# Kernel tuning notes

Hardware: AMD Instinct MI355X
Metric: run time of the kernel (lower is better)

Reference implementation:

```python
import math
import jax, jax.numpy as jnp
from jax import lax

D_MODEL = 1024
BATCH = 2
SEQ = 8192
DEPTH = 1
DEC_BATCH = 32
DEC_SEQ = 1
PAST_LEN = 16384

HEAD_DIM = 64
HEADS_PER_GROUP = 4
ATTN_GROUPS = ((128, 1), (512, 4), (2048, 16))
N_ATTN_GROUPS = len(ATTN_GROUPS)
ATTN_WIDTH = N_ATTN_GROUPS * HEADS_PER_GROUP * HEAD_DIM
ATTN_OUT_WIDTH = HEADS_PER_GROUP * HEAD_DIM
SSM_CH_PER_GROUP = 16
SSM_STATE = 64
SSM_WIDTH = D_MODEL // 2
SSM_GROUPS = SSM_WIDTH // SSM_CH_PER_GROUP
D_FF = 2816
DT_MIN = 0.01
DT_MAX = 0.1
RMS_EPS = 1e-6
Q_BLOCK = 128
COL_Q = SSM_WIDTH
COL_K = COL_Q + ATTN_WIDTH
COL_V = COL_K + ATTN_WIDTH
COL_GATE_SSM = COL_V + ATTN_WIDTH
COL_GATE_ATTN = COL_GATE_SSM + D_MODEL
IN_WIDTH = COL_GATE_ATTN + D_MODEL


def rms_norm(x, g):
    xf = x.astype(jnp.float32)
    y = xf * lax.rsqrt(jnp.mean(xf * xf, axis=-1, keepdims=True) + RMS_EPS)
    return (y * g.astype(jnp.float32)).astype(x.dtype)


def head_rms_norm(t, g):
    tf = t.astype(jnp.float32)
    y = tf * lax.rsqrt(jnp.mean(tf * tf, axis=-1, keepdims=True) + RMS_EPS)
    return (y * g.astype(jnp.float32)[:, None, :]).astype(t.dtype)


def swiglu(x, w_gate, w_up, w_down):
    return (jax.nn.silu(x @ w_gate) * (x @ w_up)) @ w_down


def ssm_discretize(a_re, a_im, log_dt, b_re, b_im):
    f32 = jnp.float32
    a_re = a_re.astype(f32)
    a_im = a_im.astype(f32)
    dt = jnp.exp(log_dt.astype(f32))[:, None]
    mag = jnp.exp(a_re * dt)
    ab_re = mag * jnp.cos(a_im * dt)
    ab_im = mag * jnp.sin(a_im * dt)
    inv = 1.0 / (a_re * a_re + a_im * a_im)
    f_re = ((ab_re - 1.0) * a_re + ab_im * a_im) * inv
    f_im = (ab_im * a_re - (ab_re - 1.0) * a_im) * inv
    b_re = b_re.astype(f32)
    b_im = b_im.astype(f32)
    bb_re = f_re[..., None] * b_re - f_im[..., None] * b_im
    bb_im = f_re[..., None] * b_im + f_im[..., None] * b_re
    return ab_re, ab_im, bb_re, bb_im


def complex_affine_combine(e1, e2):
    a1r, a1i, b1r, b1i = e1
    a2r, a2i, b2r, b2i = e2
    return (a2r * a1r - a2i * a1i,
            a2r * a1i + a2i * a1r,
            a2r * b1r - a2i * b1i + b2r,
            a2r * b1i + a2i * b1r + b2i)


def s5_branch(u, h0_re, h0_im, a_re, a_im, log_dt, b_re, b_im, c_re, c_im, d_skip, w_glu, b_glu):
    f32 = jnp.float32
    nb, seq_len, _ = u.shape
    uf = u.astype(f32)
    ab_re, ab_im, bb_re, bb_im = ssm_discretize(a_re, a_im, log_dt, b_re, b_im)
    ug = uf.reshape(nb, seq_len, SSM_GROUPS, SSM_CH_PER_GROUP)
    x_re = jnp.einsum("blgc,gpc->blgp", ug, bb_re)
    x_im = jnp.einsum("blgc,gpc->blgp", ug, bb_im)
    h0_re = h0_re.astype(f32)
    h0_im = h0_im.astype(f32)
    x_re = x_re.at[:, 0].add(ab_re * h0_re - ab_im * h0_im)
    x_im = x_im.at[:, 0].add(ab_re * h0_im + ab_im * h0_re)
    a_re_t = jnp.broadcast_to(ab_re, x_re.shape)
    a_im_t = jnp.broadcast_to(ab_im, x_im.shape)
    _, _, s_re, s_im = lax.associative_scan(
        complex_affine_combine, (a_re_t, a_im_t, x_re, x_im), axis=1)
    y = (jnp.einsum("blgp,gcp->blgc", s_re, c_re.astype(f32))
         - jnp.einsum("blgp,gcp->blgc", s_im, c_im.astype(f32)))
    y = y.reshape(nb, seq_len, SSM_WIDTH) + d_skip.astype(f32) * uf
    y = jax.nn.gelu(y)
    y = y * jax.nn.sigmoid(y @ w_glu.astype(f32) + b_glu.astype(f32))
    return y.astype(u.dtype), s_re[:, -1], s_im[:, -1]


def dilated_group_attention(q, k_ext, v_ext, pos0, window, dilation):
    nb, lq, nh, hd = q.shape
    qb = Q_BLOCK if lq % Q_BLOCK == 0 else lq
    n_blk = lq // qb
    n_keys = window // dilation + 1
    rel = jnp.arange(qb)[:, None] + window - dilation * jnp.arange(n_keys)[None, :]
    scale = HEAD_DIM ** -0.5
    qf = q.astype(jnp.float32)

    def one_block(blk):
        start = blk * qb
        qs = lax.dynamic_slice_in_dim(qf, start, qb, axis=1)
        ks = lax.dynamic_slice_in_dim(k_ext, start, qb + window, axis=1)
        vs = lax.dynamic_slice_in_dim(v_ext, start, qb + window, axis=1)
        kg = ks[:, rel].astype(jnp.float32)
        vg = vs[:, rel].astype(jnp.float32)
        s = jnp.einsum("bqhd,bqjhd->bqhj", qs, kg) * scale
        valid = (pos0 - window + start + rel) >= 0
        s = jnp.where(valid[None, :, None, :], s, -jnp.inf)
        m = jnp.max(s, axis=-1)
        p = jnp.exp(s - m[..., None])
        den = jnp.sum(p, axis=-1)
        o = jnp.einsum("bqhj,bqjhd->bqhd", p, vg) / den[..., None]
        return o, m, den

    o, m, den = lax.map(one_block, jnp.arange(n_blk))
    o = jnp.moveaxis(o, 0, 1).reshape(nb, lq, nh, hd)
    m = jnp.moveaxis(m, 0, 1).reshape(nb, lq, nh)
    den = jnp.moveaxis(den, 0, 1).reshape(nb, lq, nh)
    return o, m, den


def dilated_attention_branch(q, k, v, kv_prev, pos0):
    nb, lq = q.shape[0], q.shape[1]
    outs, maxes, dens, new_bufs = [], [], [], []
    for g, (window, dilation) in enumerate(ATTN_GROUPS):
        prev = kv_prev[g].astype(k.dtype)
        n_prev = prev.shape[1]
        pad = jnp.zeros((nb, window - n_prev, HEADS_PER_GROUP, HEAD_DIM), k.dtype)
        kg = k[:, :, g]
        vg = v[:, :, g]
        k_ext = jnp.concatenate([pad, prev[:, :, 0], kg], axis=1)
        v_ext = jnp.concatenate([pad, prev[:, :, 1], vg], axis=1)
        o, m, den = dilated_group_attention(q[:, :, g], k_ext, v_ext, pos0, window, dilation)
        outs.append(o)
        maxes.append(m)
        dens.append(den)
        kv_all = jnp.concatenate([prev, jnp.stack([kg, vg], axis=2)], axis=1)
        keep = min(window, pos0 + lq)
        new_bufs.append(kv_all[:, kv_all.shape[1] - keep:])
    m_all = jnp.stack(maxes)
    den_all = jnp.stack(dens)
    o_all = jnp.stack(outs)
    m_top = jnp.max(m_all, axis=0)
    wts = den_all * jnp.exp(m_all - m_top[None])
    out = jnp.sum(wts[..., None] * o_all, axis=0) / jnp.sum(wts, axis=0)[..., None]
    return out.reshape(nb, lq, ATTN_OUT_WIDTH).astype(q.dtype), tuple(new_bufs)


def trunk_layer(x, pos0, h0_re, h0_im, kv_prev, w):
    nb, seq_len, _ = x.shape
    x = x + 0.5 * swiglu(rms_norm(x, w["g_ffn1"]), w["w1_gate"], w["w1_up"], w["w1_down"])
    h = rms_norm(x, w["g_mix"])
    proj = h @ w["w_in"]
    heads = (nb, seq_len, N_ATTN_GROUPS, HEADS_PER_GROUP, HEAD_DIM)
    u = proj[..., :COL_Q]
    q = head_rms_norm(proj[..., COL_Q:COL_K].reshape(heads), w["g_q"])
    k = head_rms_norm(proj[..., COL_K:COL_V].reshape(heads), w["g_k"])
    v = proj[..., COL_V:COL_GATE_SSM].reshape(heads)
    gate_ssm = jax.nn.sigmoid(proj[..., COL_GATE_SSM:COL_GATE_ATTN])
    gate_attn = jax.nn.sigmoid(proj[..., COL_GATE_ATTN:])
    y_ssm, hT_re, hT_im = s5_branch(u, h0_re, h0_im, w["ssm_a_re"], w["ssm_a_im"], w["ssm_log_dt"],
                                    w["ssm_b_re"], w["ssm_b_im"], w["ssm_c_re"], w["ssm_c_im"],
                                    w["ssm_d"], w["w_glu"], w["b_glu"])
    y_attn, kv_new = dilated_attention_branch(q, k, v, kv_prev, pos0)
    mixed = gate_ssm * (y_ssm @ w["w_ssm_proj"]) + gate_attn * (y_attn @ w["w_attn_proj"])
    x = x + mixed @ w["w_o"]
    x = x + 0.5 * swiglu(rms_norm(x, w["g_ffn2"]), w["w2_gate"], w["w2_up"], w["w2_down"])
    return x, hT_re, hT_im, kv_new


def setup_inputs(seed: int = 0) -> dict:
    key = jax.random.key(seed)
    keys = iter(jax.random.split(key, 40))
    f32 = jnp.float32

    def nrm(shape, scale=1.0):
        return jax.random.normal(next(keys), shape, f32) * scale

    def gain(shape):
        return 1.0 + nrm(shape, 0.02)

    L = DEPTH
    inp = {}
    inp["x_prompt"] = nrm((BATCH, SEQ, D_MODEL))
    inp["x_sample"] = nrm((DEC_BATCH, DEC_SEQ, D_MODEL))
    for window, _ in ATTN_GROUPS:
        inp["cache_kv_w%d" % window] = nrm(
            (L, DEC_BATCH, min(window, PAST_LEN), 2, HEADS_PER_GROUP, HEAD_DIM))
    inp["state_ssm_re"] = nrm((L, DEC_BATCH, SSM_GROUPS, SSM_STATE), 0.1)
    inp["state_ssm_im"] = nrm((L, DEC_BATCH, SSM_GROUPS, SSM_STATE), 0.1)
    inp["g_ffn1"] = gain((L, D_MODEL))
    inp["w1_gate"] = nrm((L, D_MODEL, D_FF), D_MODEL ** -0.5)
    inp["w1_up"] = nrm((L, D_MODEL, D_FF), D_MODEL ** -0.5)
    inp["w1_down"] = nrm((L, D_FF, D_MODEL), D_FF ** -0.5)
    inp["g_mix"] = gain((L, D_MODEL))
    inp["w_in"] = nrm((L, D_MODEL, IN_WIDTH), D_MODEL ** -0.5)
    inp["g_q"] = gain((L, N_ATTN_GROUPS, HEAD_DIM))
    inp["g_k"] = gain((L, N_ATTN_GROUPS, HEAD_DIM))
    inp["ssm_a_re"] = -0.5 + nrm((L, SSM_GROUPS, SSM_STATE), 0.01)
    inp["ssm_a_im"] = (jnp.pi * jnp.arange(SSM_STATE, dtype=f32)
                       + nrm((L, SSM_GROUPS, SSM_STATE), 0.01))
    inp["ssm_log_dt"] = jax.random.uniform(next(keys), (L, SSM_GROUPS), f32,
                                           math.log(DT_MIN), math.log(DT_MAX))
    inp["ssm_b_re"] = nrm((L, SSM_GROUPS, SSM_STATE, SSM_CH_PER_GROUP), (2 * SSM_CH_PER_GROUP) ** -0.5)
    inp["ssm_b_im"] = nrm((L, SSM_GROUPS, SSM_STATE, SSM_CH_PER_GROUP), (2 * SSM_CH_PER_GROUP) ** -0.5)
    inp["ssm_c_re"] = nrm((L, SSM_GROUPS, SSM_CH_PER_GROUP, SSM_STATE), SSM_STATE ** -0.5)
    inp["ssm_c_im"] = nrm((L, SSM_GROUPS, SSM_CH_PER_GROUP, SSM_STATE), SSM_STATE ** -0.5)
    inp["ssm_d"] = nrm((L, SSM_WIDTH))
    inp["w_glu"] = nrm((L, SSM_WIDTH, SSM_WIDTH), SSM_WIDTH ** -0.5)
    inp["b_glu"] = nrm((L, SSM_WIDTH), 0.02)
    inp["w_ssm_proj"] = nrm((L, SSM_WIDTH, D_MODEL), SSM_WIDTH ** -0.5)
    inp["w_attn_proj"] = nrm((L, ATTN_OUT_WIDTH, D_MODEL), ATTN_OUT_WIDTH ** -0.5)
    inp["w_o"] = nrm((L, D_MODEL, D_MODEL), D_MODEL ** -0.5)
    inp["g_ffn2"] = gain((L, D_MODEL))
    inp["w2_gate"] = nrm((L, D_MODEL, D_FF), D_MODEL ** -0.5)
    inp["w2_up"] = nrm((L, D_MODEL, D_FF), D_MODEL ** -0.5)
    inp["w2_down"] = nrm((L, D_FF, D_MODEL), D_FF ** -0.5)
    return inp


def reference(x_prompt, x_sample, cache_kv_w128, cache_kv_w512, cache_kv_w2048,
              state_ssm_re, state_ssm_im,
              g_ffn1, w1_gate, w1_up, w1_down, g_mix, w_in, g_q, g_k,
              ssm_a_re, ssm_a_im, ssm_log_dt, ssm_b_re, ssm_b_im, ssm_c_re, ssm_c_im,
              ssm_d, w_glu, b_glu, w_ssm_proj, w_attn_proj, w_o,
              g_ffn2, w2_gate, w2_up, w2_down):
    caches = (cache_kv_w128, cache_kv_w512, cache_kv_w2048)
    nb_p = x_prompt.shape[0]
    y_p = x_prompt
    y_s = x_sample
    p_kv = ([], [], [])
    s_kv = ([], [], [])
    p_re, p_im, s_re, s_im = [], [], [], []
    for layer in range(DEPTH):
# ... rest of the reference not shown
```

## Files before the change

### kernel.hip

```cpp
#include <hip/hip_runtime.h>
#include <hip/hip_cooperative_groups.h>
#include <cstdio>
#include <cstdint>
namespace cg = cooperative_groups;
namespace pg8 {
#define PG8_LAS __attribute__((address_space(3)))
typedef unsigned short bf16_t;
typedef short bf16x8 __attribute__((ext_vector_type(8)));
typedef float f32x4 __attribute__((ext_vector_type(4)));
typedef unsigned u32x4 __attribute__((ext_vector_type(4)));
constexpr int BM = 256, BK = 64, HALF = 128, HTB = HALF * BK * 2  , STAGE_BYTES = 8 * HTB, NXCD = 8, WGM = 8;

__host__ __device__ __forceinline__ int lds_byte(int r, int c) { const int st = (r >> 4) * 2 + (c >> 5), rr = r & 15, cc = c & 31, ob = rr * 64 + cc * 2; return st * 1024 + (ob ^ (((ob >> 9) & 1) << 5)); }
__host__ __device__ __forceinline__ void stage_rc(int b, int& R, int& C) { const int st = b / 1024, sb = b % 1024, swz = sb ^ (((sb >> 9) & 1) << 5); R = (st >> 1) * 16 + swz / 64; C = (st & 1) * 32 + (swz % 64) / 2; }
__host__ __device__ __forceinline__ int perm32(int rho) { const int n = rho >> 4, i = rho & 15; return 8 * (i >> 2) + 4 * n + (i & 3); }

struct Unit { int pm, pn; };
struct Gemm { const bf16_t* A; const bf16_t* Bt; int M, N, K; };

struct StaticOrder {
    int nM, nN, nwg, G, c;
    __host__ __device__ void init(int M, int N, int G_, int c_) { nM = M / BM; nN = N / BM; nwg = nM * nN; G = G_; c = c_; }
    __host__ __device__ bool next(int i, Unit& u) const {
        const long L = (long)i * G + c; if (L >= nwg) return false;
// ... 178 lines not shown
DI float rstd16(const float* sq, int row) { return rsqrtf(sq[row] * (1.f / 1024.f) + EPS); }
DI int l2p(int c) { return (c & ~255) | (((c >> 5) & 1) << 7) | (((c >> 6) & 3) << 5) | (c & 31); }
#define LDS_WAIT() asm volatile("s_waitcnt lgkmcnt(0)" ::: "memory")
#define SCHED_FENCE() __builtin_amdgcn_sched_barrier(0)


typedef __attribute__((address_space(1))) unsigned gu32;
#define XB_TMO      128
#define XB_XCNT(j)  (256  + 64 * (j))
#define XB_XSUB(j)  (1280 + 64 * (j))
#define XB_XGEN(j)  (2304 + 64 * (j))
#define XB_TOP      3328
#define XB_TOPGEN   3392
#define XCD_BAR_WORDS 3456
#define XB_SPIN_CAP (1u << 18)

__device__ __forceinline__ unsigned xb_ld(unsigned* p)              { return __hip_atomic_load(p, __ATOMIC_RELAXED, __HIP_MEMORY_SCOPE_AGENT); }
__device__ __forceinline__ unsigned xb_add(unsigned* p, unsigned v) { return __hip_atomic_fetch_add(p, v, __ATOMIC_RELAXED, __HIP_MEMORY_SCOPE_AGENT); }
__device__ __forceinline__ unsigned xb_xcc_id() { return (unsigned)__builtin_amdgcn_s_getreg((3 << 11) | 20) & 0xFu; }
#define XB_SPIN(cond, bar) do { unsigned _sp = 0; while (cond) { __builtin_amdgcn_s_sleep(1); \
    if ((++_sp & 255u) == 0u) { if (xb_ld(&(bar)[XB_TMO])) break; if (_sp > XB_SPIN_CAP) { atomicAdd(&(bar)[XB_TMO], 1u); break; } } } } while (0)

struct XcdBarrier {
    unsigned* bar; unsigned x;
    volatile LAS unsigned* st;
};

__device__ __forceinline__ XcdBarrier xcd_barrier_post(unsigned* bar, volatile LAS unsigned* st) {
    XcdBarrier b; b.bar = bar; b.x = xb_xcc_id(); b.st = st;
    if (threadIdx.x == 0) (void)xb_add(&bar[XB_XCNT(b.x)], 1u);
    return b;
}
__device__ __forceinline__ void xcd_barrier_complete(unsigned* bar, unsigned x, unsigned& nloc, unsigned& nx) {
    const unsigned G = gridDim.x * gridDim.y * gridDim.z;
    unsigned sum, cnt, mine, sp = 0u;
    for (;;) {
        sum = 0u; cnt = 0u; mine = 0u;
#pragma unroll
        for (unsigned j = 0; j < 16; ++j) { const unsigned c = xb_ld(&bar[XB_XCNT(j)]); sum += c; cnt += (c > 0u) ? 1u : 0u; mine = (j == x) ? c : mine; }
        if (sum == G) break;
        __builtin_amdgcn_s_sleep(1);
        if ((++sp & 255u) == 0u) { if (xb_ld(&bar[XB_TMO])) break; if (sp > XB_SPIN_CAP) { atomicAdd(&bar[XB_TMO], 1u); break; } }
    }
    nloc = mine > 0u ? mine : 1u; nx = cnt > 0u ? cnt : 1u;
}

__device__ __forceinline__ void xcd_barrier(const XcdBarrier& b) {
    asm volatile("s_waitcnt vmcnt(0)" ::: "memory");
    __syncthreads();
    if (threadIdx.x == 0) {
        unsigned* bar = b.bar; unsigned bx = b.x; asm volatile("" : "+s"(bx));
        __builtin_amdgcn_s_waitcnt(0);
        unsigned nloc = b.st[0], nx = b.st[1];
        if (nloc == 0u) { xcd_barrier_complete(bar, bx, nloc, nx); b.st[0] = nloc; b.st[1] = nx; }
        const unsigned old = xb_add(&bar[XB_XSUB(bx)], 1u);
        const unsigned gen = old / nloc;
        if (old + 1u == (gen + 1u) * nloc) {
            __builtin_amdgcn_fence(__ATOMIC_RELEASE, "agent");
            asm volatile("s_waitcnt vmcnt(0)" ::: "memory");
            const unsigned og = xb_add(&bar[XB_TOP], 1u);
            const unsigned tg = og / nx;
            if (og + 1u == (tg + 1u) * nx) xb_add(&bar[XB_TOPGEN], 1u);
            else XB_SPIN(xb_ld(&bar[XB_TOPGEN]) == tg, bar);
            __builtin_amdgcn_fence(__ATOMIC_ACQUIRE, "agent");
            xb_add(&bar[XB_XGEN(bx)], 1u);
            asm volatile("s_waitcnt vmcnt(0)" ::: "memory");
        } else {
            XB_SPIN(xb_ld(&bar[XB_XGEN(bx)]) == gen, bar);
            __builtin_amdgcn_fence(__ATOMIC_ACQUIRE, "agent");
            asm volatile("s_waitcnt vmcnt(0)" ::: "memory");
        }
    }
    __syncthreads();
}

using pg8::Unit;
template <bool RS> struct EpiAct {
// ... 318 lines not shown
    LDS_WAIT();
    const int c = lane & 7;
#pragma unroll
    for (int j = 0; j < 4; ++j) { const int n = (lane >> 3) + 8 * j; const LAS float* sq = scr + (8 * c) * 33 + n;
        u32x4 o; o.x = pk2(sq[0 * 33], sq[1 * 33]); o.y = pk2(sq[2 * 33], sq[3 * 33]); o.z = pk2(sq[4 * 33], sq[5 * 33]); o.w = pk2(sq[6 * 33], sq[7 * 33]);
        *(u32x4*)(dst + (size_t)(p0 + n) * ldd + kofs + k0 + 8 * c) = o; }
    LDS_WAIT();
}
DI void norm_rows2_bf16(const float* x0, const float* x1, const float* g, bf16_t* o0, bf16_t* o1, int lane) {
    const f32x4* xr0 = (const f32x4*)x0 + lane; const f32x4* xr1 = (const f32x4*)x1 + lane; const f32x4* gr = (const f32x4*)g + lane;
    f32x4 v[2][4]; float s0 = 0.f, s1 = 0.f;
#pragma unroll
    for (int j = 0; j < 4; ++j) { v[0][j] = xr0[64 * j]; v[1][j] = xr1[64 * j]; }
    SCHED_FENCE();
#pragma unroll
    for (int j = 0; j < 4; ++j) { s0 += (v[0][j][0] * v[0][j][0] + v[0][j][1] * v[0][j][1]) + (v[0][j][2] * v[0][j][2] + v[0][j][3] * v[0][j][3]); s1 += (v[1][j][0] * v[1][j][0] + v[1][j][1] * v[1][j][1]) + (v[1][j][2] * v[1][j][2] + v[1][j][3] * v[1][j][3]); }
    const float r0 = rsqrtf(wave_sum(s0) * (1.f / 1024.f) + EPS), r1 = rsqrtf(wave_sum(s1) * (1.f / 1024.f) + EPS);
    u32x2* p0 = (u32x2*)o0 + lane; u32x2* p1 = (u32x2*)o1 + lane;
#pragma unroll
    for (int j = 0; j < 4; ++j) { const f32x4 gg = gr[64 * j]; const f32x4 w0 = v[0][j] * r0 * gg, w1 = v[1][j] * r1 * gg; u32x2 a, b; a.x = pk2(w0[0], w0[1]); a.y = pk2(w0[2], w0[3]); b.x = pk2(w1[0], w1[1]); b.y = pk2(w1[2], w1[3]); p0[64 * j] = a; p1[64 * j] = b; }
}

constexpr int KVR0 = 32 * 127, KVR1 = KVR0 + 32 * 511, KVR_ALL = KVR1 + 32 * 2047;
constexpr int KVQ = 3;
constexpr int KV_TAIL_P10 = 17184, KV_TAIL_P3 = 8592, KV_TAIL_ROWS = KV_TAIL_P10 + KV_TAIL_P3;
struct KvCopy { f32x4 t[KVQ][2]; f32x4* dp[KVQ]; };
DI void kv_issue(KvCopy& k, const float* c0, const float* c1, const float* c2, float* out, int slot, int lane) {
#pragma unroll
    for (int q = 0; q < KVQ; ++q) {
        const int R0 = KV_TAIL_ROWS + KVQ * slot + q; const int R = R0 < KVR_ALL ? R0 : KVR_ALL - 1;
        const int g = R < KVR0 ? 0 : (R < KVR1 ? 1 : 2); const int Rl = R - (g == 0 ? 0 : (g == 1 ? KVR0 : KVR1));
        const int w = g == 0 ? 128 : (g == 1 ? 512 : 2048), wm1 = w - 1; const int b = g == 0 ? Rl / 127 : (g == 1 ? Rl / 511 : Rl / 2047), r = Rl - b * wm1;
        const f32x4* sp = (const f32x4*)(g == 0 ? c0 : (g == 1 ? c1 : c2)) + ((size_t)b * w + r + 1) * 128 + lane;
        f32x4* d = (f32x4*)(out + (g == 0 ? O_KVS0 : (g == 1 ? O_KVS1 : O_KVS2))) + ((size_t)b * w + r) * 128 + lane;
        k.dp[q] = R0 < KVR_ALL ? d : nullptr;
        k.t[q][0] = __builtin_nontemporal_load(sp); k.t[q][1] = __builtin_nontemporal_load(sp + 64);
    }
}
DI void kv_commit(const KvCopy& k) {
#pragma unroll
    for (int q = 0; q < KVQ; ++q) if (k.dp[q]) { __builtin_nontemporal_store(k.t[q][0], k.dp[q]); __builtin_nontemporal_store(k.t[q][1], k.dp[q] + 64); }
}

struct SsmPar { float abr, abi, fr, fi; };
DI SsmPar ssm_par(const float* a_re, const float* a_im, const float* log_dt, int g, int p) {
    const float ar = a_re[g * 64 + p], ai = a_im[g * 64 + p], dt = expf(log_dt[g]);
    const float mag = expf(ar * dt); SsmPar o; o.abr = mag * cosf(ai * dt); o.abi = mag * sinf(ai * dt);
    const float inv = 1.0f / (ar * ar + ai * ai);
    o.fr = ((o.abr - 1.0f) * ar + o.abi * ai) * inv; o.fi = (o.abi * ar - (o.abr - 1.0f) * ai) * inv; return o;
}
struct SsmIn { const float *a_re, *a_im, *log_dt, *b_re, *b_im, *c_re, *c_im, *dsk; };

constexpr size_t WS_SSMT = 576 * 1024, SSMT_TC = 32 * 8 * 64 * 16, SSMT_TA = SSMT_TC + 32 * 4 * 64 * 16;
DI void ssm_build_tables(const SsmIn& W, unsigned char* tb, int g, int lane) {
    const int l15 = lane & 15, quad = lane >> 4;
    { const SsmPar sp = ssm_par(W.a_re, W.a_im, W.log_dt, g, lane); f32x2 ab = {sp.abr, sp.abi}; ((f32x2*)(tb + SSMT_TA))[g * 64 + lane] = ab; }
#pragma unroll
    for (int q = 0; q < 4; ++q) {
        const int p = 16 * q + l15; const SsmPar sp = ssm_par(W.a_re, W.a_im, W.log_dt, g, p);
        f32x4 re0 = {0, 0, 0, 0}, re1 = re0, im0 = re0, im1 = re0;
        if (quad < 2) { const float* br = W.b_re + ((size_t)(g * 64 + p)) * 16 + 8 * quad; const float* bi = W.b_im + ((size_t)(g * 64 + p)) * 16 + 8 * quad;
            const f32x4 r0 = *(const f32x4*)br, r1 = *(const f32x4*)(br + 4), i0 = *(const f32x4*)bi, i1 = *(const f32x4*)(bi + 4);
            re0 = r0 * sp.fr - i0 * sp.fi; re1 = r1 * sp.fr - i1 * sp.fi; im0 = i0 * sp.fr + r0 * sp.fi; im1 = i1 * sp.fr + r1 * sp.fi; }
        ((bf16x8*)tb)[(g * 8 + q) * 64 + lane] = frag_from_f32(re0, re1); ((bf16x8*)tb)[(g * 8 + q + 4) * 64 + lane] = frag_from_f32(im0, im1);
// ... 7 lines not shown
DI void kvshift_rows(const float* c0, const float* c1, const float* c2, float* out, int r_lo, int r_hi, int wk, int nwk, int wave, int lane) {
    const int stride = nwk * 8;
    for (int R0 = r_lo + wk * 8 + wave; R0 < r_hi; R0 += 8 * stride) {
        f32x4 t[8][2]; f32x4* dp[8];
#pragma unroll
        for (int q = 0; q < 8; ++q) {
            int R = R0 + q * stride; R = R < r_hi ? R : r_hi - 1;
            const int g = R < KVR0 ? 0 : (R < KVR1 ? 1 : 2); const int Rl = R - (g == 0 ? 0 : (g == 1 ? KVR0 : KVR1));
            const int w = g == 0 ? 128 : (g == 1 ? 512 : 2048), wm1 = w - 1; const int b = g == 0 ? Rl / 127 : (g == 1 ? Rl / 511 : Rl / 2047), r = Rl - b * wm1;
            const f32x4* sp = (const f32x4*)(g == 0 ? c0 : (g == 1 ? c1 : c2)) + ((size_t)b * w + r + 1) * 128 + lane;
            dp[q] = (f32x4*)(out + (g == 0 ? O_KVS0 : (g == 1 ? O_KVS1 : O_KVS2))) + ((size_t)b * w + r) * 128 + lane;
            t[q][0] = __builtin_nontemporal_load(sp); t[q][1] = __builtin_nontemporal_load(sp + 64);
        }
        SCHED_FENCE();
#pragma unroll
        for (int q = 0; q < 8; ++q) if (R0 + q * stride < r_hi) { __builtin_nontemporal_store(t[q][0], dp[q]); __builtin_nontemporal_store(t[q][1], dp[q] + 64); }
    }
}
DI void kvshift_tail(const float* c0, const float* c1, const float* c2, float* out, int nwg, int r_lo, int r_hi, int wave, int lane) {
    const int G = gridDim.x; const int first = nwg % G; const int wk = (int)blockIdx.x - first;
    if (wk >= 0) kvshift_rows(c0, c1, c2, out, r_lo, r_hi, wk, G - first, wave, lane);
}
template <bool PASS2>
DI void ssm_pass(LAS unsigned char* lds, const SsmIn& W, const unsigned char* TBL, const bf16_t* U, float* SEND, const float* SIN, bf16_t* YG, const KvSrc& KS) {
    const int tid = otid(), wave = tid >> 6, lane = tid & 63, l15 = lane & 15, quad = lane >> 4;
    LAS float* Xs = (LAS float*)(lds + wave * 13312);
    LAS bf16_t* Ss = (LAS bf16_t*)(lds + wave * 13312 + 8448);
    LAS bf16_t* Us = (LAS bf16_t*)(lds + wave * 13312 + 12800);
    const int NGW = gridDim.x * 8, gw = blockIdx.x * 8 + wave;
    int gcur = -1; bf16x8 bfr[8]; bf16x8 cfr[4]; float abr = 0.f, abi = 0.f, dk = 0.f;
    for (int it = gw; it < 2 * NCH * 32; it += NGW) {
        const int g = it & 31, bc = it >> 5, b = bc >> 7, ch = bc & 127;
        KvCopy kc; kv_issue(kc, KS.c0, KS.c1, KS.c2, KS.out, KS.slotbase + it, lane);
        const int rowc = b * SEQ + ch * TCH;
        bf16x8 uf[4];
#pragma unroll
        for (int sub = 0; sub < 4; ++sub) { uf[sub] = (bf16x8){0, 0, 0, 0, 0, 0, 0, 0}; if (quad < 2) uf[sub] = *(const bf16x8*)(U + (size_t)(rowc + 16 * sub + l15) * 512 + 16 * g + 8 * quad); }
        float sr = 0.f, si = 0.f;
        const size_t sbase = ((size_t)(b * NCH + ch) * 32 + g) * 128;
        if (PASS2) { sr = SIN[sbase + lane]; si = SIN[sbase + 64 + lane]; }
        __builtin_amdgcn_sched_barrier(0);
        if (g != gcur) {
            gcur = g;
            { const f32x2 ab = ((const f32x2*)(TBL + SSMT_TA))[g * 64 + lane]; abr = ab[0]; abi = ab[1]; }
#pragma unroll
            for (int q = 0; q < 8; ++q) bfr[q] = ((const bf16x8*)TBL)[(g * 8 + q) * 64 + lane];
            if (PASS2) {
#pragma unroll
                for (int s2 = 0; s2 < 4; ++s2) cfr[s2] = ((const bf16x8*)(TBL + SSMT_TC))[(g * 4 + s2) * 64 + lane];
                dk = W.dsk[g * 16 + l15];
            }
        }
#pragma unroll
        for (int sub = 0; sub < 4; ++sub) {
            const int row0 = rowc + 16 * sub;
            if (PASS2) { if (quad < 2) *(LAS bf16x8*)(Us + l15 * 16 + 8 * quad) = uf[sub]; }
#pragma unroll
            for (int nt = 0; nt < 8; ++nt) { f32x4 x = {0.f, 0.f, 0.f, 0.f}; x = MFMA16(uf[sub], bfr[nt], x);
#pragma unroll
                for (int j = 0; j < 4; ++j) Xs[(4 * quad + j) * 132 + 16 * nt + l15] = x[j]; }
            LDS_WAIT();
#pragma unroll
            for (int tok = 0; tok < 16; ++tok) {
                const float xr = Xs[tok * 132 + lane], xi = Xs[tok * 132 + 64 + lane];
                const float nr = abr * sr - abi * si + xr, ni = abr * si + abi * sr + xi; sr = nr; si = ni;
                if (PASS2) { Ss[tok * 136 + lane] = f2bf(sr); Ss[tok * 136 + 64 + lane] = f2bf(si); }
            }
            LDS_WAIT();
            if (PASS2) {
                f32x4 y = {0.f, 0.f, 0.f, 0.f};
#pragma unroll
                for (int s2 = 0; s2 < 4; ++s2) { const bf16x8 af = *(const LAS bf16x8*)(Ss + l15 * 136 + 32 * s2 + 8 * quad); y = MFMA16(af, cfr[s2], y); }
#pragma unroll
                for (int j = 0; j < 4; ++j) { const float uv = bf2f(Us[(4 * quad + j) * 16 + l15]); YG[(size_t)(row0 + 4 * quad + j) * 512 + 16 * g + l15] = f2bf(gelu_tanh(y[j] + dk * uv)); }
                LDS_WAIT();
            }
        }
        if (!PASS2) { SEND[sbase + lane] = sr; SEND[sbase + 64 + lane] = si; }
        kv_commit(kc);
    }
}

DI void ssm_carry(const SsmIn& W, const float* SEND, float* SIN, float* out_re, float* out_im) {
    for (int gt = blockIdx.x * 512 + otid(); gt < 2 * 32 * 64; gt += gridDim.x * 512) {
        const int b = gt >> 11, g = (gt >> 6) & 31, p = gt & 63;
        const SsmPar sp = ssm_par(W.a_re, W.a_im, W.log_dt, g, p);
        float tr = sp.abr, ti = sp.abi;
#pragma unroll
        for (int i = 0; i < 6; ++i) { const float nr = tr * tr - ti * ti, ni = 2.f * tr * ti; tr = nr; ti = ni; }
        float sr = 0.f, si = 0.f;
        for (int c0 = 0; c0 < NCH; c0 += 32) {
            float er[32], ei[32];
#pragma unroll
            for (int j = 0; j < 32; ++j) { const size_t o = ((size_t)(b * NCH + c0 + j) * 32 + g) * 128; er[j] = SEND[o + p]; ei[j] = SEND[o + 64 + p]; }
            SCHED_FENCE();
#pragma unroll
            for (int j = 0; j < 32; ++j) { const size_t o = ((size_t)(b * NCH + c0 + j) * 32 + g) * 128; SIN[o + p] = sr; SIN[o + 64 + p] = si;
                const float nr = tr * sr - ti * si + er[j], ni = tr * si + ti * sr + ei[j]; sr = nr; si = ni; }
        }
        out_re[gt] = sr; out_im[gt] = si;
    }
}

DI void attn_unit(int b, int g, int h, int dl, int rho, int m0, const bf16_t* Q, const bf16_t* K, const bf16_t* V, bf16_t* OG, float* ML, LAS bf16_t* Vs, int lane) {
    const int r = lane & 31, hh = lane >> 5; const int rowb = b * SEQ; const int co = g * 256 + h * 64;
    const int rowq = rowb + rho + ((m0 + r) << dl);
    bf16x8 qf[4]; bf16x8 kf[5][4];
// ... 61 lines not shown
            for (int db = 0; db < 2; ++db) {
                bf16x8 vf;
#pragma unroll
                for (int jj = 0; jj < 8; ++jj) vf[jj] = (short)Vs[(kb & 1) * 2304 + (16 * c + 8 * (jj >> 2) + 4 * hh + (jj & 3)) * 72 + 32 * db + r];
                ot[db] = MFMA32(vf, pf, ot[db]);
            }
        }
        SCHED_FENCE();
        if (kb < 4) { ATT_VSTORE((kb + 1) & 1); if (kb < 3) ATT_VLOAD(kb + 2); }
        SCHED_FENCE();
    }
    LDS_WAIT();
#undef ATT_VLOAD
#undef ATT_VSTORE
    const float inv = 1.0f / den;
    bf16_t* op = OG + ((size_t)g * MT + rowq) * 256 + h * 64;
#pragma unroll
    for (int db = 0; db < 2; ++db)
#pragma unroll
        for (int ig = 0; ig < 4; ++ig) { u32x2 w; w.x = pk2(ot[db][4 * ig] * inv, ot[db][4 * ig + 1] * inv); w.y = pk2(ot[db][4 * ig + 2] * inv, ot[db][4 * ig + 3] * inv);
            *(u32x2*)(op + 32 * db + 8 * ig + 4 * hh) = w; }
    if (hh == 0) { f32x2 ml = {mx, den}; *(f32x2*)(ML + (((size_t)g * MT + rowq) * 4 + h) * 2) = ml; }
}
DI void attn_prompt_phase(LAS unsigned char* lds, const bf16_t* Q, const bf16_t* K, const bf16_t* V, bf16_t* OG, float* ML, const KvSrc& KS) {
    const int tid = otid(); const int wave = tid >> 6, lane = tid & 63; const int NGW = gridDim.x * 8, gw = blockIdx.x * 8 + wave;
    for (int it = gw; it < 2 * 3 * 4 * 256; it += NGW) {
        const int tile = it & 255, h = (it >> 8) & 3, gb = it >> 10, g = gb % 3, b = gb / 3;
        const int dl = 2 * g;
        const int tpc = 256 >> dl;
        KvCopy kc; kv_issue(kc, KS.c0, KS.c1, KS.c2, KS.out, KS.slotbase + it, lane);
        SCHED_FENCE();
        attn_unit(b, g, h, dl, tile / tpc, 32 * (tile % tpc), Q, K, V, OG, ML, (LAS bf16_t*)(lds + wave * 9216), lane);
        SCHED_FENCE();
        kv_commit(kc);
    }
}
DI void attn_combine(const bf16_t* OG, const float* ML, bf16_t* YY) {
    for (int it = blockIdx.x * 512 + otid(); it < MT * 32; it += gridDim.x * 512) {
        const int row = it >> 5, h = (it >> 3) & 3, dc = it & 7;
        float m[3], dn[3];
#pragma unroll
        for (int g = 0; g < 3; ++g) { const f32x2 v = *(const f32x2*)(ML + (((size_t)g * MT + row) * 4 + h) * 2); m[g] = v[0]; dn[g] = v[1]; }
        const float mt = fmaxf(m[0], fmaxf(m[1], m[2]));
        f32x4 a0 = {0, 0, 0, 0}, a1 = a0; float wsum = 0.f;
#pragma unroll
        for (int g = 0; g < 3; ++g) { const float w = dn[g] * __builtin_amdgcn_exp2f(m[g] - mt); wsum += w; f32x4 o0, o1; unpack8(*(const u32x4*)(OG + ((size_t)g * MT + row) * 256 + h * 64 + 8 * dc), o0, o1); a0 += o0 * w; a1 += o1 * w; }
        const float inv = 1.0f / wsum;
        *(u32x4*)(YY + (size_t)row * 768 + 512 + h * 64 + 8 * dc) = pack8(a0 * inv, a1 * inv);
    }
}

DI void sample_attn_item(int s, int h, int g, const float* raw3, const float* gqk, const float* cp, float* ko, bf16_t* OG, float* ML, LAS float* sl, int lane) {
    const float* r3 = raw3 + (size_t)s * INW;
    const int w = g == 0 ? 128 : (g == 1 ? 512 : 2048), dl = 2 * g;
    const float q = r3[l2p(512 + 256 * g + 64 * h + lane)], k = r3[l2p(1280 + 256 * g + 64 * h + lane)], v = r3[l2p(2048 + 256 * g + 64 * h + lane)];
    const float qs = wave_sum(q * q), ks = wave_sum(k * k);
    const float qv = q * rsqrtf(qs * (1.f / 64.f) + EPS) * gqk[g * 64 + lane] * QSCALE, kn = k * rsqrtf(ks * (1.f / 64.f) + EPS) * gqk[192 + g * 64 + lane];
    sl[lane] = qv; sl[192 + lane] = v;
    ko[((size_t)(s * w + (w - 1)) * 2 + 0) * 256 + h * 64 + lane] = kn; ko[((size_t)(s * w + (w - 1)) * 2 + 1) * 256 + h * 64 + lane] = v;
    const float s0 = wave_sum(qv * kn);
    LDS_WAIT();
// ... 36 lines not shown
    for (int c = 0; c < 16; ++c) { const float u = r3[l2p(16 * g + c)]; const float bbr = sp.fr * br[c] - sp.fi * bi[c], bbi = sp.fr * bi[c] + sp.fi * br[c]; xr += bbr * u; xi += bbi * u; }
    const size_t so = (size_t)(s * 32 + g) * 64 + lane;
    const float s0r = st_re[so], s0i = st_im[so];
    const float nr = sp.abr * s0r - sp.abi * s0i + xr, ni = sp.abr * s0i + sp.abi * s0r + xi;
    out_re[so] = nr; out_im[so] = ni;
    float ysel = 0.f;
#pragma unroll
    for (int c = 0; c < 16; ++c) { const float y = wave_sum(W.c_re[(size_t)(g * 16 + c) * 64 + lane] * nr - W.c_im[(size_t)(g * 16 + c) * 64 + lane] * ni); if (lane == c) ysel = y; }
    if (lane < 16) { const float u = r3[l2p(16 * g + lane)]; YG[(size_t)(NPR + s) * 512 + 16 * g + lane] = f2bf(gelu_tanh(ysel + W.dsk[16 * g + lane] * u)); }
}

struct Args { const float* in[32]; float* out; unsigned char* ws; };

__global__ void __launch_bounds__(512, 2) mega_fwd(Args a) {
    extern __shared__ __attribute__((aligned(16))) unsigned char lds_raw[];
    LAS unsigned char* lds = (LAS unsigned char*)lds_raw;
    cg::grid_group grid = cg::this_grid();
    const int tid = threadIdx.x, lane = tid & 63, wave = __builtin_amdgcn_readfirstlane(tid >> 6);
    const int G = gridDim.x, blk = blockIdx.x, gw = blk * 8 + wave, NGW = G * 8;
    unsigned char* const ws = a.ws;
    if (tid < 16) ((LAS unsigned*)(lds + 131072))[tid] = 0u;
    __syncthreads();
    unsigned* const barw = (unsigned*)(ws + 512 * 1024);
    const XcdBarrier xb = xcd_barrier_post(barw, (volatile LAS unsigned*)(lds + 131072 + 32));
#define W1GU ((bf16_t*)(ws + WS_W1GU))
#define W1D ((bf16_t*)(ws + WS_W1D))
#define WIN ((bf16_t*)(ws + WS_WIN))
#define WGLU ((bf16_t*)(ws + WS_WGLU))
#define WSP ((bf16_t*)(ws + WS_WMIX))
#define WAP ((bf16_t*)(ws + WS_WMIX + MiB))
#define TBUF ((bf16_t*)(ws + WS_X1 + 33 * MiB))
#define WO ((bf16_t*)(ws + WS_WO))
#define W2GU ((bf16_t*)(ws + WS_W2GU))
#define W2D ((bf16_t*)(ws + WS_W2D))
#define SEND ((float*)(ws + WS_SEND))
#define SIN ((float*)(ws + WS_SIN))
#define ML ((float*)(ws + WS_ML))
#define SQ1 ((float*)(ws + WS_SQ1))
#define SQ2 ((float*)(ws + WS_SQ2))
#define SR ((float*)(ws + WS_SRAW))
#define XN ((bf16_t*)(ws + WS_XN))
#define X1B ((bf16_t*)(ws + WS_X1B))
#define ACT ((bf16_t*)(ws + WS_ACT))
#define GT ((bf16_t*)(ws + WS_G))
#define OG ((bf16_t*)(ws + WS_OG))
#define YG ((bf16_t*)(ws + WS_YG))
#define YY ((bf16_t*)(ws + WS_YY))
// ... 58 lines not shown
            TR_JOB2(I_GU, a.in[30], FF, a.in[28], W2GU, 1024, 0, 2)
            TR_JOB2(I_DN, a.in[31], DM, nullptr, W2D, FF, 0, 0)
#undef TR_JOB2
          } }
    }
    xcd_barrier(xb);
    {
        pg8::Gemm g{ACT, W1D, NPR, DM, FF}; pg8::StaticOrder S; S.init(NPR, DM, G, blk);
        EpiRes<false> E{xp, nullptr, X1B, SQ1, 0.5f};
        pg8::gemm_phase<EpiRes<false>, pg8::StaticOrder, true, true, -1>(lds, g, S, E);
        ProvAct P{raw1}; SEpiRaw SE{rawd, DM};
        skinny_phase<DM, FF>(lds, W1D, P, SE);
    }
    xcd_barrier(xb);
    {
        pg8::Gemm g{X1B, WIN, NPR, INW, DM}; pg8::StaticOrder S; S.init(NPR, INW, G, blk);
        EpiWin E{SQ1, ACT, GT, GQK, out};
        pg8::gemm_phase<EpiWin, pg8::StaticOrder, true, true>(lds, g, S, E);
        ProvX<false> P{xs, rawd, nullptr}; SEpiRawScaled SE{raw3, INW};
        skinny_phase<INW, DM>(lds, WIN, P, SE);
        kvshift_tail(a.in[2], a.in[3], a.in[4], out, 64 * 19, KV_TAIL_P10, KV_TAIL_ROWS, wave, lane);
    }
    xcd_barrier(xb);
#ifndef REP_P456
#define REP_P456 1
#endif
    for (int rep4 = 0; rep4 < REP_P456; ++rep4) {
    {
        SSM_IN(SW)
        { const KvSrc KS{a.in[2], a.in[3], a.in[4], out, 0}; ssm_pass<false>(lds, SW, ws + WS_SSMT, Ub, SEND, nullptr, nullptr, KS); }
        __syncthreads();
        { const KvSrc KS{a.in[2], a.in[3], a.in[4], out, 8192}; attn_prompt_phase(lds, Qb, Kb, Vb, OG, ML, KS); }
        LAS float* sl = (LAS float*)(lds + 110592 + wave * 2560);
        for (int it = gw; it < 384; it += NGW) { const int g = it % 3, sh = it / 3;
            sample_attn_item(sh >> 2, sh & 3, g, raw3, GQK, g == 0 ? a.in[2] : (g == 1 ? a.in[3] : a.in[4]), out + (g == 0 ? O_KVS0 : (g == 1 ? O_KVS1 : O_KVS2)), OG, ML, sl, lane); }
        for (int it = NGW - 1 - gw; it < 1024; it += NGW) sample_ssm_item(it >> 5, it & 31, SW, raw3, a.in[5], a.in[6], out + O_SRES, out + O_SIMS, YG, lane);
    }
    xcd_barrier(xb);
    {
        SSM_IN(SW)
        ssm_carry(SW, SEND, SIN, out + O_SREP, out + O_SIMP);
        attn_combine(OG, ML, YY);
    }
    xcd_barrier(xb);
    { SSM_IN(SW)
      const KvSrc KS{a.in[2], a.in[3], a.in[4], out, 14336}; ssm_pass<true>(lds, SW, ws + WS_SSMT, Ub, nullptr, SIN, YG, KS); }
    xcd_barrier(xb);
    }
    {
        { pg8::Gemm g{YG, WGLU, NPR, 512, 512}; pg8::StaticOrder S; S.init(NPR, 512, G, blk);
          EpiGlu E{YG, a.in[24], YY};
          pg8::gemm_phase<EpiGlu, pg8::StaticOrder, true, true>(lds, g, S, E); }
        { pg8::Gemm g{YY + 512, WAP, NPR, DM, 256}; pg8::StaticOrder S; S.init(NPR, DM, G, blk);
          EpiGateScale E{GT, TBUF};
          pg8::gemm_phase<EpiGateScale, pg8::StaticOrder, true, true, 768>(lds, g, S, E); }
        { ProvBf16 P{YG + (size_t)NPR * 512, 512}; SEpiRaw SE{rawglu, 512};
          skinny_phase<512, 512>(lds, WGLU, P, SE); }
        { ProvBf16 P{YY + (size_t)NPR * 768 + 512, 768}; SEpiRaw SE{rawma, DM};
          skinny_phase<DM, 256>(lds, WAP, P, SE); }
    }
    xcd_barrier(xb);
    {
        pg8::Gemm g{YY, WSP, NPR, DM, 512}; pg8::StaticOrder S; S.init(NPR, DM, G, blk);
        EpiMix2 E{GT, TBUF, MIXED};
        pg8::gemm_phase<EpiMix2, pg8::StaticOrder, true, true, 768>(lds, g, S, E);
        ProvYY P{YG, rawglu, a.in[24], YY}; SEpiRaw SE{rawms, DM};
        skinny_phase<DM, 512>(lds, WSP, P, SE);
    }
    xcd_barrier(xb);
    {
        pg8::Gemm g{MIXED, WO, NPR, DM, DM}; pg8::StaticOrder S; S.init(NPR, DM, G, blk);
// ... 15 lines not shown
    {
        pg8::Gemm g{ACT, W2D, NPR, DM, FF}; pg8::StaticOrder S; S.init(NPR, DM, G, blk);
        EpiRes<true> E{X2B, out + O_YP, nullptr, nullptr, 0.5f};
        pg8::gemm_phase<EpiRes<true>, pg8::StaticOrder, true, true, -1>(lds, g, S, E);
        ProvAct P{raw10}; SEpiFinal SE{xs, rawd, rawo, out + O_YS};
        skinny_phase<DM, FF>(lds, W2D, P, SE);
    }
}

extern "C" void kernel_launch(void* const* d_in, const int* in_sizes, int n_in, void* d_out, int out_size, void* d_ws, size_t ws_size, hipStream_t stream) {
    static int grid = 0;
    if (grid == 0) {
        if (n_in != 32 || ws_size < WS_END) { fprintf(stderr, "kernel_launch: unexpected inputs (n_in %d, ws %zu)\n", n_in, ws_size); grid = -1; return; }
        int dev = 0, cus = 0, per_cu = 0;
        hipGetDevice(&dev); hipDeviceGetAttribute(&cus, hipDeviceAttributeMultiprocessorCount, dev);
        hipFuncSetAttribute((const void*)mega_fwd, hipFuncAttributeMaxDynamicSharedMemorySize, LDS_BYTES);
        hipOccupancyMaxActiveBlocksPerMultiprocessor(&per_cu, (const void*)mega_fwd, 512, LDS_BYTES);
        if (per_cu < 1) { fprintf(stderr, "kernel_launch: occupancy query says %d blocks/CU\n", per_cu); per_cu = 1; }
        if (per_cu > 1) per_cu = 1;
        grid = cus * per_cu;
        (void)hipGetLastError();
    }
    if (grid < 0) return;
    if (hipMemsetAsync((char*)d_ws + 512 * 1024, 0, XCD_BAR_WORDS * 4, stream) != hipSuccess) { fprintf(stderr, "kernel_launch: memset of barrier words failed\n"); return; }
    Args a{};
    for (int i = 0; i < 32; ++i) a.in[i] = (const float*)d_in[i];
    a.out = (float*)d_out; a.ws = (unsigned char*)d_ws;
    void* args[] = {&a};
    hipError_t e = hipLaunchCooperativeKernel((const void*)mega_fwd, dim3(grid), dim3(512), args, LDS_BYTES, stream);
    if (e != hipSuccess) fprintf(stderr, "cooperative launch failed: %s (grid %d)\n", hipGetErrorString(e), grid);
}
```

Before: 1.097 ms.

## Split SSM and attention phases across half-grids with separate sub-barriers

After: 1.089 ms. Within noise of the previous version (-0.7%).

```diff
diff --git a/kernel.hip b/kernel.hip
--- a/kernel.hip
+++ b/kernel.hip
@@ -224,17 +224,16 @@
     if ((++_sp & 255u) == 0u) { if (xb_ld(&(bar)[XB_TMO])) break; if (_sp > XB_SPIN_CAP) { atomicAdd(&(bar)[XB_TMO], 1u); break; } } } } while (0)
 
 struct XcdBarrier {
-    unsigned* bar; unsigned x;
+    unsigned* bar; unsigned x; unsigned G;
     volatile LAS unsigned* st;
 };
 
-__device__ __forceinline__ XcdBarrier xcd_barrier_post(unsigned* bar, volatile LAS unsigned* st) {
-    XcdBarrier b; b.bar = bar; b.x = xb_xcc_id(); b.st = st;
+__device__ __forceinline__ XcdBarrier xcd_barrier_post(unsigned* bar, volatile LAS unsigned* st, unsigned G) {
+    XcdBarrier b; b.bar = bar; b.x = xb_xcc_id(); b.st = st; b.G = G;
     if (threadIdx.x == 0) (void)xb_add(&bar[XB_XCNT(b.x)], 1u);
     return b;
 }
-__device__ __forceinline__ void xcd_barrier_complete(unsigned* bar, unsigned x, unsigned& nloc, unsigned& nx) {
-    const unsigned G = gridDim.x * gridDim.y * gridDim.z;
+__device__ __forceinline__ void xcd_barrier_complete(unsigned* bar, unsigned x, unsigned G, unsigned& nloc, unsigned& nx) {
     unsigned sum, cnt, mine, sp = 0u;
     for (;;) {
         sum = 0u; cnt = 0u; mine = 0u;
@@ -254,7 +253,7 @@
         unsigned* bar = b.bar; unsigned bx = b.x; asm volatile("" : "+s"(bx));
         __builtin_amdgcn_s_waitcnt(0);
         unsigned nloc = b.st[0], nx = b.st[1];
-        if (nloc == 0u) { xcd_barrier_complete(bar, bx, nloc, nx); b.st[0] = nloc; b.st[1] = nx; }
+        if (nloc == 0u) { xcd_barrier_complete(bar, bx, b.G, nloc, nx); b.st[0] = nloc; b.st[1] = nx; }
         const unsigned old = xb_add(&bar[XB_XSUB(bx)], 1u);
         const unsigned gen = old / nloc;
         if (old + 1u == (gen + 1u) * nloc) {
@@ -619,13 +618,13 @@
 }
 
 constexpr int KVR0 = 32 * 127, KVR1 = KVR0 + 32 * 511, KVR_ALL = KVR1 + 32 * 2047;
-constexpr int KVQ = 3;
-constexpr int KV_TAIL_P10 = 17184, KV_TAIL_P3 = 8592, KV_TAIL_ROWS = KV_TAIL_P10 + KV_TAIL_P3;
+constexpr int KVQ = 4;
+constexpr int KV_TAIL_P10 = 19984, KV_TAIL_P3 = 8592, KV_TAIL_ROWS = KV_TAIL_P10 + KV_TAIL_P3;
 struct KvCopy { f32x4 t[KVQ][2]; f32x4* dp[KVQ]; };
-DI void kv_issue(KvCopy& k, const float* c0, const float* c1, const float* c2, float* out, int slot, int lane) {
-#pragma unroll
-    for (int q = 0; q < KVQ; ++q) {
-        const int R0 = KV_TAIL_ROWS + KVQ * slot + q; const int R = R0 < KVR_ALL ? R0 : KVR_ALL - 1;
+template <int NQ> DI void kv_issue(KvCopy& k, const float* c0, const float* c1, const float* c2, float* out, int rowbase, int slot, int lane) {
+#pragma unroll
+    for (int q = 0; q < NQ; ++q) {
+        const int R0 = rowbase + NQ * slot + q; const int R = R0 < KVR_ALL ? R0 : KVR_ALL - 1;
         const int g = R < KVR0 ? 0 : (R < KVR1 ? 1 : 2); const int Rl = R - (g == 0 ? 0 : (g == 1 ? KVR0 : KVR1));
         const int w = g == 0 ? 128 : (g == 1 ? 512 : 2048), wm1 = w - 1; const int b = g == 0 ? Rl / 127 : (g == 1 ? Rl / 511 : Rl / 2047), r = Rl - b * wm1;
         const f32x4* sp = (const f32x4*)(g == 0 ? c0 : (g == 1 ? c1 : c2)) + ((size_t)b * w + r + 1) * 128 + lane;
@@ -634,9 +633,9 @@
         k.t[q][0] = __builtin_nontemporal_load(sp); k.t[q][1] = __builtin_nontemporal_load(sp + 64);
     }
 }
-DI void kv_commit(const KvCopy& k) {
-#pragma unroll
-    for (int q = 0; q < KVQ; ++q) if (k.dp[q]) { __builtin_nontemporal_store(k.t[q][0], k.dp[q]); __builtin_nontemporal_store(k.t[q][1], k.dp[q] + 64); }
+template <int NQ> DI void kv_commit(const KvCopy& k) {
+#pragma unroll
+    for (int q = 0; q < NQ; ++q) if (k.dp[q]) { __builtin_nontemporal_store(k.t[q][0], k.dp[q]); __builtin_nontemporal_store(k.t[q][1], k.dp[q] + 64); }
 }
 
 struct SsmPar { float abr, abi, fr, fi; };
@@ -690,16 +689,16 @@
     if (wk >= 0) kvshift_rows(c0, c1, c2, out, r_lo, r_hi, wk, G - first, wave, lane);
 }
 template <bool PASS2>
-DI void ssm_pass(LAS unsigned char* lds, const SsmIn& W, const unsigned char* TBL, const bf16_t* U, float* SEND, const float* SIN, bf16_t* YG, const KvSrc& KS) {
+DI void ssm_pass(LAS unsigned char* lds, const SsmIn& W, const unsigned char* TBL, const bf16_t* U, float* SEND, const float* SIN, bf16_t* YG, const KvSrc& KS, int vblk, int vG) {
     const int tid = otid(), wave = tid >> 6, lane = tid & 63, l15 = lane & 15, quad = lane >> 4;
     LAS float* Xs = (LAS float*)(lds + wave * 13312);
     LAS bf16_t* Ss = (LAS bf16_t*)(lds + wave * 13312 + 8448);
     LAS bf16_t* Us = (LAS bf16_t*)(lds + wave * 13312 + 12800);
-    const int NGW = gridDim.x * 8, gw = blockIdx.x * 8 + wave;
+    const int NGW = vG * 8, gw = vblk * 8 + wave;
     int gcur = -1; bf16x8 bfr[8]; bf16x8 cfr[4]; float abr = 0.f, abi = 0.f, dk = 0.f;
     for (int it = gw; it < 2 * NCH * 32; it += NGW) {
         const int g = it & 31, bc = it >> 5, b = bc >> 7, ch = bc & 127;
-        KvCopy kc; kv_issue(kc, KS.c0, KS.c1, KS.c2, KS.out, KS.slotbase + it, lane);
+        KvCopy kc; kv_issue<2>(kc, KS.c0, KS.c1, KS.c2, KS.out, KS.slotbase, it, lane);
         const int rowc = b * SEQ + ch * TCH;
         bf16x8 uf[4];
 #pragma unroll
@@ -745,12 +744,12 @@
             }
         }
         if (!PASS2) { SEND[sbase + lane] = sr; SEND[sbase + 64 + lane] = si; }
-        kv_commit(kc);
-    }
-}
-
-DI void ssm_carry(const SsmIn& W, const float* SEND, float* SIN, float* out_re, float* out_im) {
-    for (int gt = blockIdx.x * 512 + otid(); gt < 2 * 32 * 64; gt += gridDim.x * 512) {
+        kv_commit<2>(kc);
+    }
+}
+
+DI void ssm_carry(const SsmIn& W, const float* SEND, float* SIN, float* out_re, float* out_im, int vblk, int vG) {
+    for (int gt = vblk * 512 + otid(); gt < 2 * 32 * 64; gt += vG * 512) {
         const int b = gt >> 11, g = (gt >> 6) & 31, p = gt & 63;
         const SsmPar sp = ssm_par(W.a_re, W.a_im, W.log_dt, g, p);
         float tr = sp.abr, ti = sp.abi;
@@ -858,21 +857,21 @@
             *(u32x2*)(op + 32 * db + 8 * ig + 4 * hh) = w; }
     if (hh == 0) { f32x2 ml = {mx, den}; *(f32x2*)(ML + (((size_t)g * MT + rowq) * 4 + h) * 2) = ml; }
 }
-DI void attn_prompt_phase(LAS unsigned char* lds, const bf16_t* Q, const bf16_t* K, const bf16_t* V, bf16_t* OG, float* ML, const KvSrc& KS) {
-    const int tid = otid(); const int wave = tid >> 6, lane = tid & 63; const int NGW = gridDim.x * 8, gw = blockIdx.x * 8 + wave;
+DI void attn_prompt_phase(LAS unsigned char* lds, const bf16_t* Q, const bf16_t* K, const bf16_t* V, bf16_t* OG, float* ML, const KvSrc& KS, int vblk, int vG) {
+    const int tid = otid(); const int wave = tid >> 6, lane = tid & 63; const int NGW = vG * 8, gw = vblk * 8 + wave;
     for (int it = gw; it < 2 * 3 * 4 * 256; it += NGW) {
         const int tile = it & 255, h = (it >> 8) & 3, gb = it >> 10, g = gb % 3, b = gb / 3;
         const int dl = 2 * g;
         const int tpc = 256 >> dl;
-        KvCopy kc; kv_issue(kc, KS.c0, KS.c1, KS.c2, KS.out, KS.slotbase + it, lane);
+        KvCopy kc; kv_issue<4>(kc, KS.c0, KS.c1, KS.c2, KS.out, KS.slotbase, it, lane);
         SCHED_FENCE();
         attn_unit(b, g, h, dl, tile / tpc, 32 * (tile % tpc), Q, K, V, OG, ML, (LAS bf16_t*)(lds + wave * 9216), lane);
         SCHED_FENCE();
-        kv_commit(kc);
-    }
-}
-DI void attn_combine(const bf16_t* OG, const float* ML, bf16_t* YY) {
-    for (int it = blockIdx.x * 512 + otid(); it < MT * 32; it += gridDim.x * 512) {
+        kv_commit<4>(kc);
+    }
+}
+DI void attn_combine(const bf16_t* OG, const float* ML, bf16_t* YY, int vblk, int vG) {
+    for (int it = vblk * 512 + otid(); it < MT * 32; it += vG * 512) {
         const int row = it >> 5, h = (it >> 3) & 3, dc = it & 7;
         float m[3], dn[3];
 #pragma unroll
@@ -955,7 +954,9 @@
     if (tid < 16) ((LAS unsigned*)(lds + 131072))[tid] = 0u;
     __syncthreads();
     unsigned* const barw = (unsigned*)(ws + 512 * 1024);
-    const XcdBarrier xb = xcd_barrier_post(barw, (volatile LAS unsigned*)(lds + 131072 + 32));
+    const XcdBarrier xb = xcd_barrier_post(barw, (volatile LAS unsigned*)(lds + 131072 + 32), (unsigned)G);
+    const int HG = G / 2;
+    const XcdBarrier xbh = xcd_barrier_post(barw + (blk < HG ? 4096 : 8192), (volatile LAS unsigned*)(lds + 131072 + 48), (unsigned)(blk < HG ? HG : G - HG));
 #define W1GU ((bf16_t*)(ws + WS_W1GU))
 #define W1D ((bf16_t*)(ws + WS_W1D))
 #define WIN ((bf16_t*)(ws + WS_WIN))
@@ -1060,31 +1061,25 @@
         kvshift_tail(a.in[2], a.in[3], a.in[4], out, 64 * 19, KV_TAIL_P10, KV_TAIL_ROWS, wave, lane);
     }
     xcd_barrier(xb);
-#ifndef REP_P456
-#define REP_P456 1
-#endif
-    for (int rep4 = 0; rep4 < REP_P456; ++rep4) {
-    {
+    if (blk < HG) {
         SSM_IN(SW)
-        { const KvSrc KS{a.in[2], a.in[3], a.in[4], out, 0}; ssm_pass<false>(lds, SW, ws + WS_SSMT, Ub, SEND, nullptr, nullptr, KS); }
-        __syncthreads();
-        { const KvSrc KS{a.in[2], a.in[3], a.in[4], out, 8192}; attn_prompt_phase(lds, Qb, Kb, Vb, OG, ML, KS); }
+        { const KvSrc KS{a.in[2], a.in[3], a.in[4], out, KV_TAIL_ROWS}; ssm_pass<false>(lds, SW, ws + WS_SSMT, Ub, SEND, nullptr, nullptr, KS, blk, HG); }
+        xcd_barrier(xbh);
+        ssm_carry(SW, SEND, SIN, out + O_SREP, out + O_SIMP, blk, HG);
+        xcd_barrier(xbh);
+        { const KvSrc KS{a.in[2], a.in[3], a.in[4], out, KV_TAIL_ROWS + 40960}; ssm_pass<true>(lds, SW, ws + WS_SSMT, Ub, nullptr, SIN, YG, KS, blk, HG); }
+    } else {
+        const int vblk = blk - HG, vG = G - HG, vgw = vblk * 8 + wave, vNGW = vG * 8;
+        { const KvSrc KS{a.in[2], a.in[3], a.in[4], out, KV_TAIL_ROWS + 16384}; attn_prompt_phase(lds, Qb, Kb, Vb, OG, ML, KS, vblk, vG); }
         LAS float* sl = (LAS float*)(lds + 110592 + wave * 2560);
-        for (int it = gw; it < 384; it += NGW) { const int g = it % 3, sh = it / 3;
+        for (int it = vgw; it < 384; it += vNGW) { const int g = it % 3, sh = it / 3;
             sample_attn_item(sh >> 2, sh & 3, g, raw3, GQK, g == 0 ? a.in[2] : (g == 1 ? a.in[3] : a.in[4]), out + (g == 0 ? O_KVS0 : (g == 1 ? O_KVS1 : O_KVS2)), OG, ML, sl, lane); }
-        for (int it = NGW - 1 - gw; it < 1024; it += NGW) sample_ssm_item(it >> 5, it & 31, SW, raw3, a.in[5], a.in[6], out + O_SRES, out + O_SIMS, YG, lane);
+        { SSM_IN(SW)
+          for (int it = vNGW - 1 - vgw; it < 1024; it += vNGW) sample_ssm_item(it >> 5, it & 31, SW, raw3, a.in[5], a.in[6], out + O_SRES, out + O_SIMS, YG, lane); }
+        xcd_barrier(xbh);
+        attn_combine(OG, ML, YY, vblk, vG);
     }
     xcd_barrier(xb);
-    {
-        SSM_IN(SW)
-        ssm_carry(SW, SEND, SIN, out + O_SREP, out + O_SIMP);
-        attn_combine(OG, ML, YY);
-    }
-    xcd_barrier(xb);
-    { SSM_IN(SW)
-      const KvSrc KS{a.in[2], a.in[3], a.in[4], out, 14336}; ssm_pass<true>(lds, SW, ws + WS_SSMT, Ub, nullptr, SIN, YG, KS); }
-    xcd_barrier(xb);
-    }
     {
         { pg8::Gemm g{YG, WGLU, NPR, 512, 512}; pg8::StaticOrder S; S.init(NPR, 512, G, blk);
           EpiGlu E{YG, a.in[24], YY};
@@ -1146,7 +1141,7 @@
         (void)hipGetLastError();
     }
     if (grid < 0) return;
-    if (hipMemsetAsync((char*)d_ws + 512 * 1024, 0, XCD_BAR_WORDS * 4, stream) != hipSuccess) { fprintf(stderr, "kernel_launch: memset of barrier words failed\n"); return; }
+    if (hipMemsetAsync((char*)d_ws + 512 * 1024, 0, 3 * 4096 * 4, stream) != hipSuccess) { fprintf(stderr, "kernel_launch: memset of barrier words failed\n"); return; }
     Args a{};
     for (int i = 0; i < 32; ++i) a.in[i] = (const float*)d_in[i];
     a.out = (float*)d_out; a.ws = (unsigned char*)d_ws;
```
